# Performance work log

Hardware: AMD Instinct MI355X
Metric: run time of the kernel (lower is better)

The kernel has to match this reference:

```python
import jax, jax.numpy as jnp
from jax import lax
import numpy as np

D_MODEL = 1024
BATCH = 8
SEQ = 4096
DEPTH = 2

CTX_LEN = 256
GRID_W = 64
D_GROUP = D_MODEL // 4
HG_HEADS = 4
HG_DK = D_GROUP // HG_HEADS
HG_DV = D_GROUP // HG_HEADS
HG_CHUNK = 16
RET_HEADS = 4
RET_DK = D_GROUP // RET_HEADS
RET_DV = D_GROUP // RET_HEADS
RET_CHUNK = 64
ROPE_BASE = 10000.0
GDN_HEADS = 4
GDN_DK = D_GROUP // GDN_HEADS
GDN_DV = D_GROUP // GDN_HEADS
GDN_CHUNK = 64
CONV_K = 3
S5_GROUP = 16
S5_GROUPS = D_GROUP // S5_GROUP
S5_STATE = 64
D_FF = 4 * D_MODEL
N_MOD = 6
EPS = 1e-6
LB_FLOOR = 1e-30
IN_SIZES = (D_GROUP, D_GROUP, D_GROUP, 2 * D_GROUP,
            D_GROUP, D_GROUP, D_GROUP, D_GROUP,
            3 * D_GROUP, D_GROUP, 2 * GDN_HEADS, 2 * GDN_HEADS,
            D_GROUP)
D_IN = sum(IN_SIZES)


F32 = jnp.float32


def rmsnorm(x, g):
    xf = x.astype(F32)
    return xf * lax.rsqrt(jnp.mean(xf * xf, axis=-1, keepdims=True) + EPS) * g.astype(F32)


def split_heads(a, h):
    return a.reshape(a.shape[:-1] + (h, a.shape[-1] // h))


def flip_t(a):
    return jnp.flip(a, axis=1)


def to_chunks(a, c):
    b, t = a.shape[:2]
    a = a.reshape((b, t // c, c) + a.shape[2:])
    return jnp.moveaxis(a, (1, 3), (0, 2))


def from_chunks(a):
    a = jnp.moveaxis(a, (0, 2), (1, 3))
    return a.reshape((a.shape[0], a.shape[1] * a.shape[2]) + a.shape[3:])


def gated_head_norm(o, gate, g):
    y = o * lax.rsqrt(jnp.mean(o * o, axis=-1, keepdims=True) + EPS)
    if g is not None:
        y = y * g.astype(F32)
    return y.reshape(gate.shape) * jax.nn.silu(gate)


def l2norm(a):
    return a * lax.rsqrt(jnp.sum(a * a, axis=-1, keepdims=True) + EPS)


def bidirectional_prefix_scan(core, ctx_seq, lat_seq, par, s0):
    outs_c, outs_l = [], []
    for d in range(2):
        tf = (lambda a: a) if d == 0 else flip_t
        oc, s_ctx = core(tuple(tf(a) for a in ctx_seq[d]), par[d], s0)
        ol, _ = core(tuple(tf(a) for a in lat_seq[d]), par[d], s_ctx)
        outs_c.append(tf(oc))
        outs_l.append(tf(ol))
    return outs_c[0] + outs_c[1], outs_l[0] + outs_l[1]


def gla_chunked(seq, par, s0):
    q, v, log_f = seq
    k = -jnp.expm1(log_f)
    bsz, t, h, _ = q.shape
    c = HG_CHUNK
    q, k, v, b = (to_chunks(a, c) for a in (q, k, v, log_f))
    b = jnp.cumsum(b, axis=3)
    tri = jnp.tril(jnp.ones((c, c), bool))[:, :, None]
    diff = b[..., :, None, :] - b[..., None, :, :]
    decay = jnp.where(tri, jnp.exp(jnp.minimum(diff, 0.0)), 0.0)
    attn = jnp.einsum('nbhik,nbhjk,nbhijk->nbhij', q, k, decay)
    o_intra = jnp.einsum('nbhij,nbhjv->nbhiv', attn, v)
    q_dec = q * jnp.exp(b)
    k_dec = k * jnp.exp(b[..., -1:, :] - b)
    c_dec = jnp.exp(b[..., -1, :])
    kv = jnp.einsum('nbhjk,nbhjv->nbhkv', k_dec, v)

    def step(s, xs):
        kv_n, cd_n = xs
        return s * cd_n[..., None] + kv_n, s

    s_fin, s_prev = lax.scan(step, s0, (kv, c_dec))
    o = o_intra + jnp.einsum('nbhik,nbhkv->nbhiv', q_dec, s_prev)
    return from_chunks(o), s_fin


def forget_log(f_raw, lb):
    return jnp.logaddexp(jnp.log(jnp.maximum(lb, LB_FLOOR)) + jax.nn.log_sigmoid(-f_raw),
                         jax.nn.log_sigmoid(f_raw))


def hgrn2_mixer(pc, pl, lb, norm_g):
    def prep(p):
        q, i, g, f = p
        q = split_heads(jax.nn.silu(q), HG_HEADS) * HG_DK ** -0.5
        v = split_heads(i, HG_HEADS)
        f_dir = jnp.split(f, 2, axis=-1)
        seqs = tuple((q, v, split_heads(forget_log(f_dir[d], lb[d]), HG_HEADS)) for d in range(2))
        return seqs, g
    sc, gc = prep(pc)
    sl, gl = prep(pl)
    s0 = jnp.zeros((pc[0].shape[0], HG_HEADS, HG_DK, HG_DV), F32)
    oc, ol = bidirectional_prefix_scan(gla_chunked, sc, sl, ((), ()), s0)
    return gated_head_norm(oc, gc, norm_g), gated_head_norm(ol, gl, norm_g)


def rope(x, pos):
    half = x.shape[-1] // 2
    inv = ROPE_BASE ** (-jnp.arange(half, dtype=F32) / half)
    ang = pos.astype(F32)[:, None] * inv[None, :]
    cos = jnp.cos(ang)[None, :, None, :]
    sin = jnp.sin(ang)[None, :, None, :]
    x1, x2 = x[..., :half], x[..., half:]
    return jnp.concatenate([x1 * cos - x2 * sin, x1 * sin + x2 * cos], axis=-1)


def retention_chunked(seq, par, s0):
    q, k, v = seq
    (log_g,) = par
    c = RET_CHUNK
    q, k, v = (to_chunks(a, c) for a in (q, k, v))
    idx = jnp.arange(c, dtype=F32)
    lg = log_g[:, None]
    rel = idx[:, None] - idx[None, :]
    dmat = jnp.where(rel >= 0, jnp.exp(jnp.maximum(rel, 0.0)[None] * lg[..., None]), 0.0)
    attn = jnp.einsum('nbhik,nbhjk->nbhij', q, k) * dmat
    o_intra = jnp.einsum('nbhij,nbhjv->nbhiv', attn, v)
    q_dec = jnp.exp((idx + 1.0)[None, :] * lg)
    k_dec = jnp.exp((c - 1.0 - idx)[None, :] * lg)
    c_dec = jnp.exp(c * log_g)
    kv = jnp.einsum('nbhjk,hj,nbhjv->nbhkv', k, k_dec, v)

    def step(s, kv_n):
        return s * c_dec[:, None, None] + kv_n, s

    s_fin, s_prev = lax.scan(step, s0, kv)
    o = o_intra + jnp.einsum('nbhik,hi,nbhkv->nbhiv', q, q_dec, s_prev)
    return from_chunks(o), s_fin


def retention_mixer(pc, pl, log_gamma, pos_c, pos_l):
    def prep(p, pos):
        q, k, v, g = p
        q = rope(split_heads(q, RET_HEADS), pos)
        k = rope(split_heads(k, RET_HEADS), pos) * RET_DK ** -0.5
        s = (q, k, split_heads(v, RET_HEADS))
        return (s, s), g
    sc, gc = prep(pc, pos_c)
    sl, gl = prep(pl, pos_l)
    s0 = jnp.zeros((pc[0].shape[0], RET_HEADS, RET_DK, RET_DV), F32)
    par = ((log_gamma[0],), (log_gamma[1],))
    oc, ol = bidirectional_prefix_scan(retention_chunked, sc, sl, par, s0)
    return gated_head_norm(oc, gc, None), gated_head_norm(ol, gl, None)


def gated_delta_chunked(seq, par, s0):
    c = GDN_CHUNK
    q, k, v, log_a, beta = (to_chunks(a, c) for a in seq)
    dv = v.shape[-1]
    g = jnp.cumsum(log_a, axis=-1)
    tri = jnp.tril(jnp.ones((c, c), bool))
    strict = jnp.tril(jnp.ones((c, c), bool), -1)
    diff = g[..., :, None] - g[..., None, :]
    lmat = jnp.where(tri, jnp.exp(jnp.minimum(diff, 0.0)), 0.0)
    kb = k * beta[..., None]
    a_mat = jnp.where(strict, jnp.einsum('nbhik,nbhjk->nbhij', kb, k) * lmat, 0.0)
    rhs = jnp.concatenate([v * beta[..., None], kb * jnp.exp(g)[..., None]], axis=-1)
    uw = lax.linalg.triangular_solve(a_mat + jnp.eye(c, dtype=F32), rhs, left_side=True, lower=True)
    u, w = uw[..., :dv], uw[..., dv:]
    qk = jnp.where(tri, jnp.einsum('nbhik,nbhjk->nbhij', q, k) * lmat, 0.0)
    q_dec = q * jnp.exp(g)[..., None]
    k_dec = k * jnp.exp(g[..., -1:] - g)[..., None]
    c_dec = jnp.exp(g[..., -1])

    def step(s, xs):
        u_n, w_n, qk_n, qd_n, kd_n, cd_n = xs
        v_new = u_n - jnp.einsum('bhck,bhkv->bhcv', w_n, s)
        o_n = jnp.einsum('bhck,bhkv->bhcv', qd_n, s) + jnp.einsum('bhij,bhjv->bhiv', qk_n, v_new)
        s = s * cd_n[..., None, None] + jnp.einsum('bhck,bhcv->bhkv', kd_n, v_new)
        return s, o_n

    s_fin, o = lax.scan(step, s0, (u, w, qk, q_dec, k_dec, c_dec))
    return from_chunks(o), s_fin


def depthwise_conv2d(x, w):
    ch = x.shape[-1]
    return lax.conv_general_dilated(x, w[:, :, None, :], window_strides=(1, 1), padding='SAME',
                                    dimension_numbers=('NHWC', 'HWIO', 'NHWC'),
                                    feature_group_count=ch)


def gdn_mixer(pc, pl, rows, conv_w, a_log, dt_bias, norm_g):
    conv_w = conv_w.astype(F32)

    def prep(p, n_rows):
        qkv, g, a, b = p
        bsz, t, ch = qkv.shape
        grid = qkv.reshape(bsz, n_rows, t // n_rows, ch)
        qkv = jax.nn.silu(depthwise_conv2d(grid, conv_w)).reshape(bsz, t, ch)
        q, k, v = jnp.split(qkv, 3, axis=-1)
        q = l2norm(split_heads(q, GDN_HEADS)) * GDN_DK ** -0.5
        k = l2norm(split_heads(k, GDN_HEADS))
        v = split_heads(v, GDN_HEADS)
        a_dir = jnp.split(a, 2, axis=-1)
        b_dir = jnp.split(b, 2, axis=-1)
        seqs = tuple((q, k, v,
                      -jnp.exp(a_log[d]) * jax.nn.softplus(a_dir[d] + dt_bias[d]),
                      jax.nn.sigmoid(b_dir[d])) for d in range(2))
        return seqs, g
    sc, gc = prep(pc, 1)
    sl, gl = prep(pl, rows)
    s0 = jnp.zeros((pc[0].shape[0], GDN_HEADS, GDN_DK, GDN_DV), F32)
    oc, ol = bidirectional_prefix_scan(gated_delta_chunked, sc, sl, ((), ()), s0)
    return gated_head_norm(oc, gc, norm_g), gated_head_norm(ol, gl, norm_g)


def s5_core(seq, par, s0):
    (u,) = seq
    lam_re, lam_im, log_dt, b_re, b_im, c_re, c_im = par
    bsz, t, _ = u.shape
    ug = u.reshape(bsz, t, S5_GROUPS, S5_GROUP)
    dt = jnp.exp(log_dt)[:, None]
    mag = jnp.exp(lam_re * dt)
    ar, ai = mag * jnp.cos(lam_im * dt), mag * jnp.sin(lam_im * dt)
    den = lam_re * lam_re + lam_im * lam_im
    nr, ni = ar - 1.0, ai
    fr = (nr * lam_re + ni * lam_im) / den
    fi = (ni * lam_re - nr * lam_im) / den
    bbr = fr[..., None] * b_re - fi[..., None] * b_im
    bbi = fr[..., None] * b_im + fi[..., None] * b_re
    xr = jnp.einsum('gpc,btgc->tbgp', bbr, ug)
    xi = jnp.einsum('gpc,btgc->tbgp', bbi, ug)
    h0r, h0i = s0
    xr = xr.at[0].add(ar * h0r - ai * h0i)
    xi = xi.at[0].add(ar * h0i + ai * h0r)
    a_r = jnp.broadcast_to(ar, (t, 1) + ar.shape)
    a_i = jnp.broadcast_to(ai, (t, 1) + ai.shape)

    def combine(e1, e2):
        a1r, a1i, b1r, b1i = e1
        a2r, a2i, b2r, b2i = e2
# ... rest of the reference not shown
```

## Files before the change

### kernel.hip

```cpp
#include <hip/hip_runtime.h>
#include <hip/hip_cooperative_groups.h>
#include <cstdio>
#include <cstdint>
namespace cg = cooperative_groups;

#ifndef MK_MULTI
#define MK_MULTI 0
#endif
#ifndef CHAIN_DUP
#define CHAIN_DUP 0
#endif
#ifndef HG_DUP
#define HG_DUP 0
#endif

#define LAS __attribute__((address_space(3)))
typedef unsigned short bf16_t;
typedef short bf16x8 __attribute__((ext_vector_type(8)));
typedef float f32x4 __attribute__((ext_vector_type(4)));
typedef float f32x2 __attribute__((ext_vector_type(2)));
typedef unsigned u32x4 __attribute__((ext_vector_type(4)));
typedef unsigned u32x2 __attribute__((ext_vector_type(2)));

constexpr int NB = 8, TLAT = 4096, TCTX = 256, DM = 1024, DEPTH = 2, DG = 256, DIN = 3600, NZ = 3584, DFF = 4096;
constexpr int MCTX = NB * TCTX, MLAT = NB * TLAT, MALL = MCTX + MLAT;
constexpr int TSEQ = TCTX + TLAT;
constexpr float EPS = 1e-6f;
constexpr int ZC_HQ = 0, ZC_HI = 256, ZC_HG = 512, ZC_HF = 768, ZC_RQ = 1280, ZC_RK = 1536, ZC_RV = 1792, ZC_RG = 2048, ZC_GQKV = 2304, ZC_GG = 3072, ZC_SU = 3328;

constexpr size_t SZ_WIN = (size_t)NZ * DM * 2, SZ_WOUT = (size_t)DM * DM * 2, SZ_W1 = (size_t)DFF * DM * 2, SZ_W2 = (size_t)DM * DFF * 2, SZ_GLU = (size_t)DG * DG * 2, SZ_WAB = 16 * DM * 4;
constexpr size_t SZ_WL = SZ_WIN + SZ_WOUT + SZ_W1 + SZ_W2 + SZ_GLU + SZ_WAB;
constexpr size_t WS_W = 0;
constexpr size_t WS_MOD = WS_W + 2 * SZ_WL;
constexpr size_t WS_ROPE = WS_MOD + (size_t)2 * 9 * 6144 * 4;
constexpr size_t WS_LB = WS_ROPE + (size_t)TSEQ * 32 * 2 * 4;
constexpr size_t WS_S5P = WS_LB + 4096;
constexpr size_t WS_XC = WS_S5P + (size_t)2 * 2 * 16 * 64 * 34 * 4;
constexpr size_t WS_AB = WS_XC + (size_t)MCTX * DM * 4;
constexpr size_t WS_HB = WS_AB + (size_t)MALL * 16 * 4;
constexpr size_t WS_Z = WS_HB + (size_t)MALL * DM * 2;
constexpr size_t WS_OF = WS_Z + (size_t)MALL * NZ * 2;
constexpr size_t WS_OB = WS_OF + (size_t)MALL * DM * 2;
constexpr size_t WS_END = WS_OB + (size_t)MALL * DM * 2;
constexpr size_t WS_CTL = WS_END;
constexpr size_t CTL_BYTES = 16384;
constexpr size_t WS_TOTAL = WS_CTL + CTL_BYTES;
constexpr size_t WS_U = WS_Z;
static_assert(WS_U + (size_t)MALL * DFF * 2 <= WS_END, "U overlay");
static_assert(WS_MOD % 256 == 0 && WS_ROPE % 256 == 0 && WS_S5P % 256 == 0 && WS_XC % 256 == 0 && WS_AB % 256 == 0 && WS_HB % 256 == 0 && WS_Z % 256 == 0 && WS_OF % 256 == 0, "align");

constexpr int LDS_BYTES = 147456;
constexpr int NSP = 11, NPHASE = 2 + 2 * NSP;

struct Params {
    const float* in[30];
    float* out;
    unsigned char* ws;
    int ph_lo, ph_hi;
};
typedef const __attribute__((address_space(4))) Params* KP;
struct TC { int tid, bid, G; };

__device__ __forceinline__ unsigned f2bf(float f) { unsigned u = __builtin_bit_cast(unsigned, f); return (u + 0x7fffu + ((u >> 16) & 1u)) >> 16; }
typedef __bf16 bf16x2_t __attribute__((ext_vector_type(2)));
__device__ __forceinline__ unsigned pk2(float lo, float hi) { const f32x2 v = {lo, hi}; return __builtin_bit_cast(unsigned, __builtin_convertvector(v, bf16x2_t)); }
__device__ __forceinline__ float bflo(unsigned w) { return __builtin_bit_cast(float, w << 16); }
__device__ __forceinline__ float bfhi(unsigned w) { return __builtin_bit_cast(float, w & 0xffff0000u); }
__device__ __forceinline__ float wave_sum(float v) {
#pragma unroll
    for (int o = 1; o < 64; o <<= 1) v += __shfl_xor(v, o);
    return v;
}
__device__ __forceinline__ float quad_sum(float x) {
    x += __builtin_bit_cast(float, __builtin_amdgcn_mov_dpp(__builtin_bit_cast(int, x), 0xB1, 0xf, 0xf, true));
    x += __builtin_bit_cast(float, __builtin_amdgcn_mov_dpp(__builtin_bit_cast(int, x), 0x4E, 0xf, 0xf, true));
    return x;
}
__device__ __forceinline__ float sigmoidf_(float x) { return __builtin_amdgcn_rcpf(1.0f + __builtin_amdgcn_exp2f(-1.4426950408889634f * x)); }
__device__ __forceinline__ float siluf_(float x) { return x / (1.0f + __expf(-x)); }
__device__ __forceinline__ float gelu_tanh(float x) { const float u = 0.7978845608028654f * (x + 0.044715f * x * x * x); return 0.5f * x * (1.0f + tanhf(u)); }
__device__ __forceinline__ float reduce16(float (&p)[16], int lane) {
    bool b = (lane & 32) != 0;
#pragma unroll
    for (int i = 0; i < 8; ++i) { const float keep = b ? p[i + 8] : p[i], send = b ? p[i] : p[i + 8]; p[i] = keep + __shfl_xor(send, 32); }
    b = (lane & 16) != 0;
#pragma unroll
    for (int i = 0; i < 4; ++i) { const float keep = b ? p[i + 4] : p[i], send = b ? p[i] : p[i + 4]; p[i] = keep + __shfl_xor(send, 16); }
    b = (lane & 8) != 0;
#pragma unroll
    for (int i = 0; i < 2; ++i) { const float keep = b ? p[i + 2] : p[i], send = b ? p[i] : p[i + 2]; p[i] = keep + __shfl_xor(send, 8); }
    b = (lane & 4) != 0;
    { const float keep = b ? p[1] : p[0], send = b ? p[0] : p[1]; p[0] = keep + __shfl_xor(send, 4); }
    p[0] += __shfl_xor(p[0], 2); p[0] += __shfl_xor(p[0], 1);
    return p[0];
}
__device__ __forceinline__ int seq_row(int b, int d, int j) {
    if (j < TCTX) return b * TCTX + (d ? (TCTX - 1 - j) : j);
    const int t = j - TCTX; return MCTX + b * TLAT + (d ? (TLAT - 1 - t) : t);
}

__device__ __forceinline__ int seq_row0(int b, int d, int j0) { return __builtin_amdgcn_readfirstlane(seq_row(b, d, j0)); }

namespace pg8 {
constexpr int BM = 256, BK = 64, HALF = 128, HTB = HALF * BK * 2, STAGE_BYTES = 8 * HTB, NXCD = 8, WGM = 8;
__host__ __device__ __forceinline__ int lds_byte(int r, int c) { const int st = (r >> 4) * 2 + (c >> 5), rr = r & 15, cc = c & 31, ob = rr * 64 + cc * 2; return st * 1024 + (ob ^ (((ob >> 9) & 1) << 5)); }
__host__ __device__ __forceinline__ void stage_rc(int b, int& R, int& C) { const int st = b / 1024, sb = b % 1024, swz = sb ^ (((sb >> 9) & 1) << 5); R = (st >> 1) * 16 + swz / 64; C = (st & 1) * 32 + (swz % 64) / 2; }
__host__ __device__ __forceinline__ int perm32(int rho) { const int n = rho >> 4, i = rho & 15; return 8 * (i >> 2) + 4 * n + (i & 3); }
struct Unit { int pm, pn; };
struct Gemm { const bf16_t* A; const bf16_t* Bt; int M, N, K, lda; };
struct StaticOrder {
    int nM, nN, nwg, G, c;
    __device__ void init(int M, int N, int G_, int c_) { nM = M / BM; nN = N / BM; nwg = nM * nN; G = G_; c = c_; }
    __device__ bool next(int i, Unit& u) const {
        const long L = (long)i * G + c; if (L >= nwg) return false;
        int wgid = (int)L; { const int q = nwg / NXCD, r = nwg % NXCD, xcd = wgid % NXCD, off = wgid / NXCD; wgid = (xcd < r ? xcd * (q + 1) : r * (q + 1) + (xcd - r) * q) + off; }
        const int nig = WGM * nN, gid = wgid / nig, fm = gid * WGM, gsz = (nM - fm) < WGM ? (nM - fm) : WGM;
        u.pm = fm + ((wgid % nig) % gsz); u.pn = (wgid % nig) / gsz; return true;
    }
};
template <class Epi>
__device__ __forceinline__ void gemm_phase(const TC tc, LAS unsigned char* lds, const Gemm g, const StaticOrder& S, const Epi& E) {
    const int tid = tc.tid, wid = __builtin_amdgcn_readfirstlane(tid >> 6), lane = tid & 63, wr = wid >> 2, wc = wid & 3, fr = lane & 15, fq = lane >> 4;
    const int K = g.K, nt = K / BK, lda = g.lda;
    unsigned voffA[2], voffB[2];
#pragma unroll
    for (int i = 0; i < 2; ++i) { int R, C; stage_rc(tid * 16 + i * 8192, R, C); const int Rb = Epi::PERM ? ((R & ~31) + perm32(R & 31)) : R;
        voffA[i] = (unsigned)(R * lda + C) * 2u; voffB[i] = (unsigned)(Rb * K + C) * 2u; }
    const size_t kstep = (size_t)(BK * 2);
    const size_t hstepA = (size_t)HALF * lda * 2, hstepB = (size_t)HALF * K * 2;
    const size_t tstepA = 2 * hstepA, tstepB = 2 * hstepB;
    const unsigned ldsw = (unsigned)wid * 1024u;
    const int aoff = lds_byte(wr * 64 + fr, fq * 8), boff = lds_byte(wc * 32 + fr, fq * 8);
#define PG8_SA(b, h) (((b) * 2 + (h)) * HTB)
#define PG8_SB(b, h) ((4 + (b) * 2 + (h)) * HTB)
#define PG8_STAGE(bufoff, gbase, voff) do { _Pragma("unroll") for (int _i = 0; _i < 2; ++_i) \
        __builtin_amdgcn_global_load_lds((const unsigned*)((const char*)(gbase) + (voff)[_i]), (LAS unsigned*)(lds + (bufoff) + ldsw + _i * 8192), 16, 0, 0); } while (0)
#define PG8_LDA(dst, b, h) do { _Pragma("unroll") for (int m = 0; m < 4; ++m) _Pragma("unroll") for (int k = 0; k < 2; ++k) dst[m][k] = *(const LAS bf16x8*)(lds + PG8_SA(b, h) + aoff + m * 2048 + k * 1024); } while (0)
#define PG8_LDB(dst, b, h) do { _Pragma("unroll") for (int n = 0; n < 2; ++n) _Pragma("unroll") for (int k = 0; k < 2; ++k) dst[n][k] = *(const LAS bf16x8*)(lds + PG8_SB(b, h) + boff + n * 2048 + k * 1024); } while (0)
#define PG8_MMA(ai, bj, At, Bt) do { __builtin_amdgcn_s_setprio(1); _Pragma("unroll") for (int m = 0; m < 4; ++m) _Pragma("unroll") for (int n = 0; n < 2; ++n) _Pragma("unroll") for (int k = 0; k < 2; ++k) \
        acc[ai][bj][m][n] = __builtin_amdgcn_mfma_f32_16x16x32_bf16(Bt[n][k], At[m][k], acc[ai][bj][m][n], 0, 0, 0); __builtin_amdgcn_s_setprio(0); } while (0)
#define PG8_WAIT_V(n) asm volatile("s_waitcnt vmcnt(" #n ")" ::: "memory")
#define PG8_WAIT_L(n) asm volatile("s_waitcnt lgkmcnt(" #n ")" ::: "memory")
#define PG8_BAR __builtin_amdgcn_s_barrier()
#define PG8_SCHED __builtin_amdgcn_sched_barrier(0)
    Unit cur, nxt; int ui = 0;
    if (!S.next(0, cur)) return;
    f32x4 acc[2][2][4][2];
#pragma unroll
    for (int a = 0; a < 2; ++a)
#pragma unroll
        for (int b = 0; b < 2; ++b)
#pragma unroll
            for (int m = 0; m < 4; ++m)
#pragma unroll
                for (int n = 0; n < 2; ++n) acc[a][b][m][n] = (f32x4){0.f, 0.f, 0.f, 0.f};
    bf16x8 At[4][2], B0[2][2], B1[2][2];
    const char* cA = (const char*)g.A + (size_t)cur.pm * tstepA; const char* cB = (const char*)g.Bt + (size_t)cur.pn * tstepB;
    PG8_STAGE(PG8_SB(0, 0), cB, voffB); PG8_STAGE(PG8_SB(0, 1), cB + hstepB, voffB); PG8_STAGE(PG8_SA(0, 0), cA, voffA); PG8_STAGE(PG8_SA(0, 1), cA + hstepA, voffA);
    if (wr == 1) PG8_BAR;
    PG8_WAIT_V(2); PG8_BAR;
    PG8_STAGE(PG8_SB(1, 0), cB + kstep, voffB); PG8_STAGE(PG8_SA(1, 0), cA + kstep, voffA); PG8_STAGE(PG8_SB(1, 1), cB + hstepB + kstep, voffB);
    PG8_WAIT_V(6); PG8_BAR;
    for (;;) {
        const bool has_next = S.next(ui + 1, nxt);
        const char* nA = has_next ? (const char*)g.A + (size_t)nxt.pm * tstepA : cA; const char* nB = has_next ? (const char*)g.Bt + (size_t)nxt.pn * tstepB : cB;
        for (int t = 0; t < nt; t += 2) {
            const bool last = (t == nt - 2);
            const char* a1 = cA + (size_t)(t + 1) * kstep;
            const char* a2 = last ? nA : cA + (size_t)(t + 2) * kstep; const char* b2 = last ? nB : cB + (size_t)(t + 2) * kstep;
            const char* a3 = a2 + kstep; const char* b3 = b2 + kstep;
            PG8_LDB(B0, 0, 0); PG8_LDB(B1, 0, 1); PG8_SCHED; PG8_LDA(At, 0, 0); PG8_STAGE(PG8_SA(1, 1), a1 + hstepA, voffA);
            PG8_WAIT_V(8); PG8_WAIT_L(0); PG8_BAR; PG8_MMA(0, 0, At, B0); PG8_MMA(0, 1, At, B1); PG8_BAR; PG8_SCHED;
            PG8_LDA(At, 0, 1); PG8_STAGE(PG8_SB(0, 0), b2, voffB); PG8_STAGE(PG8_SB(0, 1), b2 + hstepB, voffB); PG8_STAGE(PG8_SA(0, 0), a2, voffA);
            PG8_WAIT_V(8); PG8_WAIT_L(0); PG8_BAR; PG8_MMA(1, 0, At, B0); PG8_MMA(1, 1, At, B1); PG8_BAR; PG8_SCHED;
            PG8_LDB(B0, 1, 0); PG8_LDB(B1, 1, 1); PG8_SCHED; PG8_LDA(At, 1, 0); PG8_STAGE(PG8_SA(0, 1), a2 + hstepA, voffA);
            PG8_WAIT_V(8); PG8_WAIT_L(0); PG8_BAR; PG8_MMA(0, 0, At, B0); PG8_MMA(0, 1, At, B1); PG8_BAR; PG8_SCHED;
            PG8_LDA(At, 1, 1); PG8_STAGE(PG8_SB(1, 0), b3, voffB); PG8_STAGE(PG8_SB(1, 1), b3 + hstepB, voffB); PG8_STAGE(PG8_SA(1, 0), a3, voffA);
            PG8_WAIT_V(8); PG8_WAIT_L(0); PG8_BAR; PG8_MMA(1, 0, At, B0); PG8_MMA(1, 1, At, B1); PG8_BAR; PG8_SCHED;
        }
        if (wr == 0) PG8_BAR;
        E(acc, cur, wr, wc, fr, fq);
        if (!has_next) break;
#pragma unroll
        for (int a = 0; a < 2; ++a)
#pragma unroll
            for (int b = 0; b < 2; ++b)
#pragma unroll
                for (int m = 0; m < 4; ++m)
#pragma unroll
                    for (int n = 0; n < 2; ++n) acc[a][b][m][n] = (f32x4){0.f, 0.f, 0.f, 0.f};
        cur = nxt; cA = nA; cB = nB; ++ui;
        if (wr == 1) PG8_BAR;
    }
    PG8_WAIT_V(0);
    PG8_BAR;
#undef PG8_SA
#undef PG8_SB
#undef PG8_STAGE
#undef PG8_LDA
#undef PG8_LDB
#undef PG8_MMA
#undef PG8_WAIT_V
#undef PG8_WAIT_L
#undef PG8_BAR
#undef PG8_SCHED
}

template <int ACT> struct EpiBf {
    static constexpr bool PERM = true;
    bf16_t* O; int ldc;
    __device__ __forceinline__ void operator()(const f32x4 (&acc)[2][2][4][2], const Unit& u, int wr, int wc, int fr, int fq) const {
        const int row0 = u.pm * BM + wr * 64 + fr, col0 = u.pn * BM + wc * 32 + 8 * fq;
#pragma unroll
        for (int ai = 0; ai < 2; ++ai)
#pragma unroll
            for (int m = 0; m < 4; ++m) { bf16_t* rowp = O + (size_t)(row0 + ai * HALF + m * 16) * ldc + col0;
#pragma unroll
                for (int bj = 0; bj < 2; ++bj) { f32x4 v0 = acc[ai][bj][m][0], v1 = acc[ai][bj][m][1];
                    if (ACT == 1) {
#pragma unroll
                        for (int e = 0; e < 4; ++e) { const float a = fmaxf(v0[e], 0.f), b = fmaxf(v1[e], 0.f); v0[e] = a * a; v1[e] = b * b; } }
                    u32x4 w; w.x = pk2(v0[0], v0[1]); w.y = pk2(v0[2], v0[3]); w.z = pk2(v1[0], v1[1]); w.w = pk2(v1[2], v1[3]);
                    *(u32x4*)(rowp + bj * HALF) = w; } }
    }
};
struct EpiRes {
    static constexpr bool PERM = false;
    const float* in_lat; const float* in_ctx; float* out_lat; float* out_ctx; const float* gate; int pm_off;
    __device__ __forceinline__ void operator()(const f32x4 (&acc)[2][2][4][2], const Unit& u, int wr, int wc, int fr, int fq) const {
        const int gpm = u.pm + pm_off;
        const float* rin; float* rout; int v;
        if (gpm < 8) { rin = in_ctx + (size_t)gpm * 256 * DM; rout = out_ctx + (size_t)gpm * 256 * DM; v = 8; }
        else { rin = in_lat + (size_t)(gpm - 8) * 256 * DM; rout = out_lat + (size_t)(gpm - 8) * 256 * DM; v = (gpm - 8) >> 4; }
        const int col0 = u.pn * BM + wc * 32 + 4 * fq;
        const float* gp = gate + (size_t)v * 6144 + col0;
        f32x4 gv[2][2];
#pragma unroll
        for (int bj = 0; bj < 2; ++bj)
#pragma unroll
            for (int n = 0; n < 2; ++n) gv[bj][n] = *(const f32x4*)(gp + bj * HALF + n * 16);
#pragma unroll
        for (int ai = 0; ai < 2; ++ai)
#pragma unroll
            for (int m = 0; m < 4; ++m) { const size_t off = (size_t)(ai * HALF + wr * 64 + m * 16 + fr) * DM + col0;
#pragma unroll
                for (int bj = 0; bj < 2; ++bj)
#pragma unroll
                    for (int n = 0; n < 2; ++n) { const f32x4 x = *(const f32x4*)(rin + off + bj * HALF + n * 16); *(f32x4*)(rout + off + bj * HALF + n * 16) = x + gv[bj][n] * acc[ai][bj][m][n]; }
                asm volatile("" ::: "memory"); }
    }
};
}

__device__ __forceinline__ void transpose_item(const float* W, int ldw, int c0, int K, bf16_t* WT, int nblk, LAS float* scr, int item, int lane) {
    const int kb = item / nblk, nb = item % nblk, k0 = 64 * kb, n0 = 32 * nb;
#pragma unroll 8
    for (int i = 0; i < 32; ++i) { const int kk = 2 * i + (lane >> 5); scr[kk * 33 + (lane & 31)] = W[(size_t)(k0 + kk) * ldw + c0 + n0 + (lane & 31)]; }
    asm volatile("s_waitcnt lgkmcnt(0)" ::: "memory");
    const int c = lane & 7;
#pragma unroll
    for (int j = 0; j < 4; ++j) { const int n = (lane >> 3) + 8 * j; const LAS float* s = scr + (8 * c) * 33 + n;
        u32x4 o; o.x = pk2(s[0 * 33], s[1 * 33]); o.y = pk2(s[2 * 33], s[3 * 33]); o.z = pk2(s[4 * 33], s[5 * 33]); o.w = pk2(s[6 * 33], s[7 * 33]);
        *(u32x4*)(WT + (size_t)(n0 + n) * K + k0 + 8 * c) = o; }
    asm volatile("s_waitcnt lgkmcnt(0)" ::: "memory");
}

__device__ __forceinline__ void phase_prologue(const TC tc, KP P, LAS unsigned char* lds) {
    const int tid = tc.tid, lane = tid & 63, wave = tid >> 6;
    const int G = tc.G, gw = tc.bid * 8 + wave, NGW = G * 8;
    unsigned char* ws = P->ws;
    {
        LAS float* scr = (LAS float*)(lds + wave * 8704);
        constexpr int I_IN_A = 16 * 104, I_IN_B = 16 * 8, I_OUT = 16 * 32, I_1 = 16 * 128, I_2 = 64 * 32, I_G = 4 * 8;
        constexpr int I_L = I_IN_A + I_IN_B + I_OUT + I_1 + I_2 + I_G;
        for (int it = gw; it < 2 * I_L; it += NGW) {
            const int l = it / I_L; int r = it % I_L;
            unsigned char* wl = ws + WS_W + (size_t)l * SZ_WL;
            bf16_t* win = (bf16_t*)wl; bf16_t* wout = (bf16_t*)(wl + SZ_WIN); bf16_t* w1 = (bf16_t*)(wl + SZ_WIN + SZ_WOUT); bf16_t* w2 = (bf16_t*)(wl + SZ_WIN + SZ_WOUT + SZ_W1);
            bf16_t* wg = (bf16_t*)(wl + SZ_WIN + SZ_WOUT + SZ_W1 + SZ_W2);
            if (r < I_IN_A) { transpose_item(P->in[8] + (size_t)l * DM * DIN, DIN, 0, DM, win, 104, scr, r, lane); continue; } r -= I_IN_A;
            if (r < I_IN_B) { transpose_item(P->in[8] + (size_t)l * DM * DIN, DIN, 3344, DM, win + (size_t)3328 * DM, 8, scr, r, lane); continue; } r -= I_IN_B;
            if (r < I_OUT) { transpose_item(P->in[26] + (size_t)l * DM * DM, DM, 0, DM, wout, 32, scr, r, lane); continue; } r -= I_OUT;
            if (r < I_1) { transpose_item(P->in[27] + (size_t)l * DM * DFF, DFF, 0, DM, w1, 128, scr, r, lane); continue; } r -= I_1;
            if (r < I_2) { transpose_item(P->in[28] + (size_t)l * DFF * DM, DM, 0, DFF, w2, 32, scr, r, lane); continue; } r -= I_2;
            transpose_item(P->in[24] + (size_t)l * DG * DG, DG, 0, DG, wg, 8, scr, r, lane);
        }
    }
    const int gt = tc.bid * 512 + tid, NGT = G * 512;
    for (int i = gt; i < 2 * 16 * DM; i += NGT) { const int l = i / (16 * DM), c = (i / DM) % 16, k = i % DM;
        ((float*)(ws + WS_W + (size_t)l * SZ_WL + SZ_WL - SZ_WAB))[c * DM + k] = P->in[8][(size_t)l * DM * DIN + (size_t)k * DIN + 3328 + c]; }
    for (int i = gt; i < TSEQ * 32; i += NGT) { const int pos = i >> 5, f = i & 31;
        const float inv = powf(10000.0f, -(float)f / 32.0f); const float ang = (float)pos * inv; float s, c; sincosf(ang, &s, &c);
        ((f32x2*)(ws + WS_ROPE))[i] = (f32x2){c, s}; }
    for (int i = gt; i < 2 * DG; i += NGT) { const float a = P->in[9][i], b = P->in[9][2 * DG + i]; const float mx = fmaxf(a, b), ea = expf(a - mx), eb = expf(b - mx);
        float* lb = (float*)(ws + WS_LB); lb[i] = 0.f; lb[2 * DG + i] = eb / (ea + eb); }
    for (int i = gt; i < 2 * 2 * 16 * 64; i += NGT) { const int p = i & 63, g = (i >> 6) & 15, d = (i >> 10) & 1, l = i >> 11;
        const float lr = P->in[16][i], li = P->in[17][i]; const float dt = expf(P->in[18][(l * 2 + d) * 16 + g]);
        const float mag = expf(lr * dt); float sn, cs; sincosf(li * dt, &sn, &cs); const float ar = mag * cs, ai = mag * sn;
        const float den = lr * lr + li * li, nr = ar - 1.0f, ni = ai; const float fr = (nr * lr + ni * li) / den, fi = (ni * lr - nr * li) / den;
        float* o = (float*)(ws + WS_S5P) + (size_t)i * 34; o[0] = ar; o[1] = ai;
        const float* bre = P->in[19] + ((size_t)(l * 16 + g) * 64 + p) * 16; const float* bim = P->in[20] + ((size_t)(l * 16 + g) * 64 + p) * 16;
        for (int c = 0; c < 16; ++c) { o[2 + c] = fr * bre[c] - fi * bim[c]; o[18 + c] = fr * bim[c] + fi * bre[c]; } }
    __syncthreads();
    {
        LAS float* sc = (LAS float*)lds;
        LAS float* red = (LAS float*)(lds + 36864);
        for (int i = tid; i < 9 * DM; i += 512) { const int v = i >> 10, k = i & 1023; const float x = v < 8 ? P->in[1][v * DM + k] : P->in[3][k]; sc[i] = siluf_(x); }
        __syncthreads();
        for (int item = tc.bid; item < 2 * 96; item += G) {
            const int l = item / 96, cg0 = (item % 96) * 64;
            const int c4 = (tid & 15) * 4, kl = tid >> 4;
            const float* W = P->in[4] + (size_t)l * DM * 6144 + cg0 + c4;
            f32x4 a[9];
#pragma unroll
            for (int v = 0; v < 9; ++v) a[v] = (f32x4){0.f, 0.f, 0.f, 0.f};
            for (int k = kl; k < DM; k += 32) { const f32x4 w = *(const f32x4*)(W + (size_t)k * 6144);
#pragma unroll
                for (int v = 0; v < 9; ++v) a[v] += w * sc[v * DM + k]; }
#pragma unroll
            for (int v = 0; v < 9; ++v) *(LAS f32x4*)(red + kl * 576 + v * 64 + c4) = a[v];
            __syncthreads();
            for (int o = tid; o < 576; o += 512) { float s = 0.f; for (int q = 0; q < 32; ++q) s += red[q * 576 + o];
                const int v = o >> 6, c = cg0 + (o & 63);
                ((float*)(ws + WS_MOD))[((size_t)l * 9 + v) * 6144 + c] = s + P->in[5][l * 6144 + c]; }
            __syncthreads();
        }
    }
}

__device__ __forceinline__ void phase_norm(const TC tc, KP P, LAS unsigned char* lds, int l, int which, const float* src_lat, const float* src_ctx, int r0, bool do_ab) {
    const int tid = tc.tid, lane = tid & 63, wave = tid >> 6;
    const int gw = tc.bid * 8 + wave, NGW = tc.G * 8;
    unsigned char* ws = P->ws;
    LAS float* wab = (LAS float*)lds;
    if (do_ab) { const float* src = (const float*)(ws + WS_W + (size_t)l * SZ_WL + SZ_WL - SZ_WAB);
        for (int i = tid; i < 16 * DM / 4; i += 512) ((LAS f32x4*)wab)[i] = ((const f32x4*)src)[i];
        __syncthreads(); }
    const float* gvec = P->in[which ? 7 : 6] + l * DM;
    const float* mod = (const float*)(ws + WS_MOD) + (size_t)l * 9 * 6144;
    bf16_t* H = (bf16_t*)(ws + WS_HB);
    float* AB = (float*)(ws + WS_AB);
    const int per = (MALL - r0 + NGW - 1) / NGW, rbeg = r0 + gw * per, rend = (rbeg + per < MALL) ? rbeg + per : MALL;
    int vcur = -1; f32x4 gs[4], sh[4], x[4], nx[4];
    auto rowptr = [&](int r) -> const float* { return r < MCTX ? src_ctx + (size_t)r * DM : src_lat + (size_t)(r - MCTX) * DM; };
    if (rbeg < rend) {
#pragma unroll
        for (int j = 0; j < 4; ++j) nx[j] = ((const f32x4*)rowptr(rbeg))[j * 64 + lane]; }
    for (int r = rbeg; r < rend; ++r) {
        const int v = r < MCTX ? 8 : (r - MCTX) >> 12;
#pragma unroll
        for (int j = 0; j < 4; ++j) x[j] = nx[j];
        if (r + 1 < rend) {
#pragma unroll
            for (int j = 0; j < 4; ++j) nx[j] = ((const f32x4*)rowptr(r + 1))[j * 64 + lane]; }
        if (v != vcur) { vcur = v;
            const float* shp = mod + (size_t)v * 6144 + (which ? 3 : 0) * DM; const float* scl = mod + (size_t)v * 6144 + (which ? 4 : 1) * DM;
#pragma unroll
            for (int j = 0; j < 4; ++j) { gs[j] = ((const f32x4*)gvec)[j * 64 + lane] * (1.0f + ((const f32x4*)scl)[j * 64 + lane]); sh[j] = ((const f32x4*)shp)[j * 64 + lane]; } }
        float ss = 0.f;
#pragma unroll
        for (int j = 0; j < 4; ++j) ss += (x[j].x * x[j].x + x[j].y * x[j].y) + (x[j].z * x[j].z + x[j].w * x[j].w);
        const float rstd = rsqrtf(wave_sum(ss) * (1.0f / DM) + EPS);
#pragma unroll
        for (int j = 0; j < 4; ++j) { x[j] = x[j] * rstd * gs[j] + sh[j];
            u32x2 w; w.x = pk2(x[j].x, x[j].y); w.y = pk2(x[j].z, x[j].w);
            ((u32x2*)(H + (size_t)r * DM))[j * 64 + lane] = w; }
        if (do_ab) {
#pragma unroll 1
            for (int cq = 0; cq < 4; ++cq) {
                float p[4];
#pragma unroll
                for (int c = 0; c < 4; ++c) { float a = 0.f;
#pragma unroll
                    for (int j = 0; j < 4; ++j) { const f32x4 w = *(const LAS f32x4*)(wab + (cq * 4 + c) * DM + (j * 64 + lane) * 4); a += (x[j].x * w.x + x[j].y * w.y) + (x[j].z * w.z + x[j].w * w.w); }
                    p[c] = a; }
                bool bb = (lane & 32) != 0;
                { const float k0 = bb ? p[2] : p[0], s0 = bb ? p[0] : p[2], k1 = bb ? p[3] : p[1], s1 = bb ? p[1] : p[3]; p[0] = k0 + __shfl_xor(s0, 32); p[1] = k1 + __shfl_xor(s1, 32); }
                bb = (lane & 16) != 0;
                { const float k0 = bb ? p[1] : p[0], s0 = bb ? p[0] : p[1]; p[0] = k0 + __shfl_xor(s0, 16); }
                float tot = p[0];
                tot += __shfl_xor(tot, 8); tot += __shfl_xor(tot, 4); tot += __shfl_xor(tot, 2); tot += __shfl_xor(tot, 1);
                if ((lane & 15) == 0) { const int c = cq * 4 + 2 * ((lane >> 5) & 1) + ((lane >> 4) & 1);
                    float o;
                    if (c < 8) { const int d = c >> 2, h = c & 3; const float xx = tot + P->in[14][(l * 2 + d) * 4 + h]; const float sp = xx > 20.f ? xx : log1pf(expf(xx));
                        o = -expf(P->in[13][(l * 2 + d) * 4 + h]) * sp; }
                    else o = 1.0f / (1.0f + expf(-tot));
                    AB[(size_t)r * 16 + c] = o; }
            }
        }
    }
}

__device__ __forceinline__ void phase_mixpre(const TC tc, KP P, int l) {
    const int tid = tc.tid, lane = tid & 63, wave = tid >> 6;
    const int gw = tc.bid * 8 + wave, NGW = tc.G * 8;
    unsigned char* ws = P->ws;
    bf16_t* Z = (bf16_t*)(ws + WS_Z);
    bf16_t* QC = (bf16_t*)(ws + WS_HB);
    const float* lb = (const float*)(ws + WS_LB) + l * 2 * DG;
    const f32x2* rope = (const f32x2*)(ws + WS_ROPE);
    const float* cw = P->in[12] + (size_t)l * 9 * 768;
    f32x4 cwr[27];
#pragma unroll
    for (int i = 0; i < 27; ++i) cwr[i] = *(const f32x4*)(cw + (i / 3) * 768 + (i % 3) * 256 + lane * 4);
    for (int r = gw; r < MALL; r += NGW) {
        bf16_t* zr = Z + (size_t)r * NZ;
        int pos, b, s; bool isctx = r < MCTX;
// ... 764 lines not shown
        const unsigned old = xb_add(&bar[XB_XSUB(x)], 1u);
        const unsigned gen = old / nloc;
        if (old + 1u == (gen + 1u) * nloc) {
            __builtin_amdgcn_fence(__ATOMIC_RELEASE, "agent");
            asm volatile("s_waitcnt vmcnt(0)" ::: "memory");
            const unsigned og = xb_add(&bar[XB_TOP], 1u);
            const unsigned tg = og / nx;
            if (og + 1u == (tg + 1u) * nx) xb_add(&bar[XB_TOPGEN], 1u);
            else XB_SPIN(xb_ld(&bar[XB_TOPGEN]) == tg, bar);
            __builtin_amdgcn_fence(__ATOMIC_ACQUIRE, "agent");
            xb_add(&bar[XB_XGEN(x)], 1u);
            asm volatile("s_waitcnt vmcnt(0)" ::: "memory");
        } else {
            XB_SPIN(xb_ld(&bar[XB_XGEN(x)]) == gen, bar);
            __builtin_amdgcn_fence(__ATOMIC_ACQUIRE, "agent");
            asm volatile("s_waitcnt vmcnt(0)" ::: "memory");
        }
    }
    __syncthreads();
}

__global__ void __launch_bounds__(512, 2) mega(Params Pk) {
    extern __shared__ __attribute__((aligned(16))) unsigned char lds_raw[];
    LAS unsigned char* lds = (LAS unsigned char*)lds_raw;
    cg::grid_group grid = cg::this_grid();
    volatile LAS unsigned* bst = (volatile LAS unsigned*)(lds + LDS_BYTES - 64);
    if (threadIdx.x < 16) bst[threadIdx.x] = 0u;
    __syncthreads();
    if (threadIdx.x == 0) (void)xb_add((unsigned*)(Pk.ws + WS_CTL) + XB_XCNT(xb_xcc_id()), 1u);
#ifndef PROBE_DUP
#define PROBE_DUP 0
#endif
    for (int phx = Pk.ph_lo * 2; phx < Pk.ph_hi * 2; ++phx) {
        const int ph = phx >> 1;
        if (phx & 1) { if (!(PROBE_DUP && ph >= 1 && ph < NPHASE - 1 && ((PROBE_DUP >> ((ph - 1) % NSP)) & 1))) continue; xcd_barrier((unsigned*)(Pk.ws + WS_CTL), bst, threadIdx.x, gridDim.x); }
        KP P = (KP)__builtin_amdgcn_kernarg_segment_ptr();
        asm volatile("" : "+s"(P));
        TC tc; tc.tid = threadIdx.x; tc.bid = blockIdx.x; tc.G = gridDim.x;
        asm volatile("" : "+v"(tc.tid)); asm volatile("" : "+s"(tc.bid)); asm volatile("" : "+s"(tc.G));
        unsigned char* ws = P->ws;
#ifndef PHMASK
#define PHMASK 0xFFFF
#endif
        if (ph == 0) { if (PHMASK & 1) phase_prologue(tc, P, lds); }
        else if (ph == NPHASE - 1) { if (PHMASK & 2) phase_final(tc, P); }
        else {
            const int l = (ph - 1) / NSP, sp = (ph - 1) % NSP;
            const int pm_off = (l == DEPTH - 1) ? 8 : 0, r0 = pm_off * 256, Mrows = MALL - r0;
#define WL(off) ((const bf16_t*)(ws + WS_W + (size_t)l * SZ_WL + (off)))
#define HB_ ((bf16_t*)(ws + WS_HB))
#define XC_ ((float*)(ws + WS_XC))
#define MODL ((const float*)(ws + WS_MOD) + (size_t)l * 9 * 6144)
            switch (sp) {
            case 0: if (PHMASK & (1 << 2)) phase_norm(tc, P, lds, l, 0, (l == 0) ? P->in[0] : (const float*)P->out, (l == 0) ? P->in[2] : (const float*)XC_, 0, true); break;
            case 1: if (PHMASK & (1 << 3)) { pg8::Gemm g{HB_, WL(0), MALL, NZ, DM, DM}; pg8::StaticOrder S; S.init(MALL, NZ, tc.G, tc.bid); pg8::EpiBf<0> E{(bf16_t*)(ws + WS_Z), NZ}; pg8::gemm_phase(tc, lds, g, S, E); } break;
            case 2: if (PHMASK & (1 << 4)) phase_mixpre(tc, P, l); break;
            case 3: if (PHMASK & (1 << 5)) { if (CHAIN_NEW & 4) phase_gdnpre(tc, P, lds, l); } break;
            case 4: if (PHMASK & (1 << 6)) phase_mixscan(tc, P, lds, l); break;
            case 5: if (PHMASK & (1 << 7)) phase_combine(tc, P, l, r0); break;
            case 6: if (PHMASK & (1 << 8)) phase_glu(tc, P, lds, l, r0); break;
            case 7: if (PHMASK & (1 << 9)) { pg8::Gemm g{HB_ + (size_t)r0 * DM, WL(SZ_WIN), Mrows, DM, DM, DM}; pg8::StaticOrder S; S.init(Mrows, DM, tc.G, tc.bid);
                      pg8::EpiRes E{(l == 0) ? P->in[0] : (const float*)P->out, (l == 0) ? P->in[2] : (const float*)XC_, P->out, XC_, MODL + 2 * DM, pm_off}; pg8::gemm_phase(tc, lds, g, S, E); } break;
            case 8: if (PHMASK & (1 << 10)) phase_norm(tc, P, lds, l, 1, P->out, XC_, r0, false); break;
            case 9: if (PHMASK & (1 << 11)) { pg8::Gemm g{HB_ + (size_t)r0 * DM, WL(SZ_WIN + SZ_WOUT), Mrows, DFF, DM, DM}; pg8::StaticOrder S; S.init(Mrows, DFF, tc.G, tc.bid); pg8::EpiBf<1> E{(bf16_t*)(ws + WS_U) + (size_t)r0 * DFF, DFF}; pg8::gemm_phase(tc, lds, g, S, E); } break;
            case 10: if (PHMASK & (1 << 12)) { pg8::Gemm g{(const bf16_t*)(ws + WS_U) + (size_t)r0 * DFF, WL(SZ_WIN + SZ_WOUT + SZ_W1), Mrows, DM, DFF, DFF}; pg8::StaticOrder S; S.init(Mrows, DM, tc.G, tc.bid);
                      pg8::EpiRes E{P->out, XC_, P->out, XC_, MODL + 5 * DM, pm_off}; pg8::gemm_phase(tc, lds, g, S, E); } break;
            }
        }
        if (ph + 1 < Pk.ph_hi) { if (ph == Pk.ph_lo) grid.sync(); else xcd_barrier((unsigned*)(P->ws + WS_CTL), bst, tc.tid, (unsigned)tc.G); }
    }
}

extern "C" void kernel_launch(void* const* d_in, const int* in_sizes, int n_in, void* d_out, int out_size, void* d_ws, size_t ws_size, hipStream_t stream) {
    static int grid = 0;
    if (grid == 0) {
        if (n_in != 30 || in_sizes[0] != MLAT * DM || out_size != MLAT * DM || ws_size < WS_TOTAL) {
            fprintf(stderr, "kernel_launch: unexpected shapes: n_in %d in0 %d out %d ws %zu (need %zu)\n", n_in, n_in > 0 ? in_sizes[0] : -1, out_size, ws_size, (size_t)WS_TOTAL); grid = -1; return; }
        int dev = 0, cus = 0, per_cu = 0;
        hipGetDevice(&dev); hipDeviceGetAttribute(&cus, hipDeviceAttributeMultiprocessorCount, dev);
        if (hipFuncSetAttribute((const void*)mega, hipFuncAttributeMaxDynamicSharedMemorySize, LDS_BYTES) != hipSuccess) { fprintf(stderr, "kernel_launch: hipFuncSetAttribute failed\n"); grid = -1; return; }
        if (hipOccupancyMaxActiveBlocksPerMultiprocessor(&per_cu, (const void*)mega, 512, LDS_BYTES) != hipSuccess || per_cu < 1) { fprintf(stderr, "kernel_launch: occupancy query failed (%d)\n", per_cu); (void)hipGetLastError(); per_cu = 1; }
        grid = cus * 1;
        if (per_cu < 1) grid = -1;
    }
    if (grid < 0) return;
    if (hipMemsetAsync((char*)d_ws + WS_CTL, 0, CTL_BYTES, stream) != hipSuccess) { fprintf(stderr, "kernel_launch: memset failed\n"); return; }
    Params p{};
    for (int i = 0; i < 30; ++i) p.in[i] = (const float*)d_in[i];
    p.out = (float*)d_out; p.ws = (unsigned char*)d_ws;
#if MK_MULTI
    for (int ph = 0; ph < NPHASE; ++ph) { p.ph_lo = ph; p.ph_hi = ph + 1; hipLaunchKernelGGL(mega, dim3(grid), dim3(512), LDS_BYTES, stream, p); }
#else
    p.ph_lo = 0; p.ph_hi = NPHASE;
    void* args[] = {&p};
    hipError_t e = hipLaunchCooperativeKernel((const void*)mega, dim3(grid), dim3(512), args, LDS_BYTES, stream);
    if (e != hipSuccess) fprintf(stderr, "cooperative launch failed: %s (grid %d)\n", hipGetErrorString(e), grid);
#endif
}
```

Measured before the change: 3.573 ms.

## Split-K the context rows of layer-0 MLP down-projection and fold reduction into next norm

For the first layer's MLP down-projection, latent tiles run as usual while the context tiles are split eight ways along K. Each split writes fp32 partials to a workspace slab, and the following layer's input norm sums the slabs and applies the residual gate before normalizing context rows. This aims to remove the tail imbalance where a few long-K context tiles idle most workgroups. It adds extra slab traffic and an extra block barrier in the norm phase. Separately, wave_sum is rewritten to use DPP row operations plus a readlane instead of xor shuffles.

```diff
diff --git a/kernel.hip b/kernel.hip
--- a/kernel.hip
+++ b/kernel.hip
@@ -67,9 +67,12 @@
 __device__ __forceinline__ float bflo(unsigned w) { return __builtin_bit_cast(float, w << 16); }
 __device__ __forceinline__ float bfhi(unsigned w) { return __builtin_bit_cast(float, w & 0xffff0000u); }
 __device__ __forceinline__ float wave_sum(float v) {
-#pragma unroll
-    for (int o = 1; o < 64; o <<= 1) v += __shfl_xor(v, o);
-    return v;
+#define WS_DPP(ctrl, rmask, bc) v += __builtin_bit_cast(float, __builtin_amdgcn_update_dpp(0, __builtin_bit_cast(int, v), ctrl, rmask, 0xf, bc))
+    WS_DPP(0x111, 0xf, true); WS_DPP(0x112, 0xf, true); WS_DPP(0x114, 0xf, true); WS_DPP(0x118, 0xf, true);
+    WS_DPP(0x142, 0xa, false);
+    WS_DPP(0x143, 0xc, false);
+#undef WS_DPP
+    return __builtin_bit_cast(float, __builtin_amdgcn_readlane(__builtin_bit_cast(int, v), 63));
 }
 __device__ __forceinline__ float quad_sum(float x) {
     x += __builtin_bit_cast(float, __builtin_amdgcn_mov_dpp(__builtin_bit_cast(int, x), 0xB1, 0xf, 0xf, true));
@@ -106,7 +109,7 @@
 __host__ __device__ __forceinline__ int lds_byte(int r, int c) { const int st = (r >> 4) * 2 + (c >> 5), rr = r & 15, cc = c & 31, ob = rr * 64 + cc * 2; return st * 1024 + (ob ^ (((ob >> 9) & 1) << 5)); }
 __host__ __device__ __forceinline__ void stage_rc(int b, int& R, int& C) { const int st = b / 1024, sb = b % 1024, swz = sb ^ (((sb >> 9) & 1) << 5); R = (st >> 1) * 16 + swz / 64; C = (st & 1) * 32 + (swz % 64) / 2; }
 __host__ __device__ __forceinline__ int perm32(int rho) { const int n = rho >> 4, i = rho & 15; return 8 * (i >> 2) + 4 * n + (i & 3); }
-struct Unit { int pm, pn; };
+struct Unit { int pm, pn, k0, nt, split; };
 struct Gemm { const bf16_t* A; const bf16_t* Bt; int M, N, K, lda; };
 struct StaticOrder {
     int nM, nN, nwg, G, c;
@@ -115,13 +118,27 @@
         const long L = (long)i * G + c; if (L >= nwg) return false;
         int wgid = (int)L; { const int q = nwg / NXCD, r = nwg % NXCD, xcd = wgid % NXCD, off = wgid / NXCD; wgid = (xcd < r ? xcd * (q + 1) : r * (q + 1) + (xcd - r) * q) + off; }
         const int nig = WGM * nN, gid = wgid / nig, fm = gid * WGM, gsz = (nM - fm) < WGM ? (nM - fm) : WGM;
-        u.pm = fm + ((wgid % nig) % gsz); u.pn = (wgid % nig) / gsz; return true;
-    }
+        u.pm = fm + ((wgid % nig) % gsz); u.pn = (wgid % nig) / gsz; u.k0 = 0; u.nt = KT; u.split = 0; return true;
+    }
+    int KT;
 };
-template <class Epi>
-__device__ __forceinline__ void gemm_phase(const TC tc, LAS unsigned char* lds, const Gemm g, const StaticOrder& S, const Epi& E) {
+struct SplitOrder {
+    StaticOrder base; int G, c, KT;
+    __device__ void init(int N, int K, int G_, int c_) { base.init(MLAT, N, G_, c_); base.KT = K / BK; G = G_; c = c_; KT = K / BK; }
+    __device__ bool next(int i, Unit& u) const {
+        const int L = i * G + c;
+        if (L < base.nwg) { base.next(i, u); u.pm += 8; return true; }
+        const int idx = L - base.nwg; if (idx >= 256) return false;
+#ifdef SPLIT_OFF
+        if (idx >= 32) return false; u.pm = idx >> 2; u.pn = idx & 3; u.k0 = 0; u.nt = KT; u.split = 0; return true;
+#endif
+        const int ks = idx & 7, tile = idx >> 3; u.pm = tile >> 2; u.pn = tile & 3; u.k0 = ks * (KT / 8) * BK; u.nt = KT / 8; u.split = ks + 1; return true;
+    }
+};
+template <class Epi, class Sched>
+__device__ __forceinline__ void gemm_phase(const TC tc, LAS unsigned char* lds, const Gemm g, const Sched& S, const Epi& E) {
     const int tid = tc.tid, wid = __builtin_amdgcn_readfirstlane(tid >> 6), lane = tid & 63, wr = wid >> 2, wc = wid & 3, fr = lane & 15, fq = lane >> 4;
-    const int K = g.K, nt = K / BK, lda = g.lda;
+    const int K = g.K, lda = g.lda;
     unsigned voffA[2], voffB[2];
 #pragma unroll
     for (int i = 0; i < 2; ++i) { int R, C; stage_rc(tid * 16 + i * 8192, R, C); const int Rb = Epi::PERM ? ((R & ~31) + perm32(R & 31)) : R;
@@ -155,7 +172,7 @@
 #pragma unroll
                 for (int n = 0; n < 2; ++n) acc[a][b][m][n] = (f32x4){0.f, 0.f, 0.f, 0.f};
     bf16x8 At[4][2], B0[2][2], B1[2][2];
-    const char* cA = (const char*)g.A + (size_t)cur.pm * tstepA; const char* cB = (const char*)g.Bt + (size_t)cur.pn * tstepB;
+    const char* cA = (const char*)g.A + (size_t)cur.pm * tstepA + (size_t)cur.k0 * 2; const char* cB = (const char*)g.Bt + (size_t)cur.pn * tstepB + (size_t)cur.k0 * 2;
     PG8_STAGE(PG8_SB(0, 0), cB, voffB); PG8_STAGE(PG8_SB(0, 1), cB + hstepB, voffB); PG8_STAGE(PG8_SA(0, 0), cA, voffA); PG8_STAGE(PG8_SA(0, 1), cA + hstepA, voffA);
     if (wr == 1) PG8_BAR;
     PG8_WAIT_V(2); PG8_BAR;
@@ -163,7 +180,8 @@
     PG8_WAIT_V(6); PG8_BAR;
     for (;;) {
         const bool has_next = S.next(ui + 1, nxt);
-        const char* nA = has_next ? (const char*)g.A + (size_t)nxt.pm * tstepA : cA; const char* nB = has_next ? (const char*)g.Bt + (size_t)nxt.pn * tstepB : cB;
+        const char* nA = has_next ? (const char*)g.A + (size_t)nxt.pm * tstepA + (size_t)nxt.k0 * 2 : cA; const char* nB = has_next ? (const char*)g.Bt + (size_t)nxt.pn * tstepB + (size_t)nxt.k0 * 2 : cB;
+        const int nt = cur.nt;
         for (int t = 0; t < nt; t += 2) {
             const bool last = (t == nt - 2);
             const char* a1 = cA + (size_t)(t + 1) * kstep;
@@ -227,7 +245,21 @@
 struct EpiRes {
     static constexpr bool PERM = false;
     const float* in_lat; const float* in_ctx; float* out_lat; float* out_ctx; const float* gate; int pm_off;
+    float* slab;
     __device__ __forceinline__ void operator()(const f32x4 (&acc)[2][2][4][2], const Unit& u, int wr, int wc, int fr, int fq) const {
+        if (u.split) {
+            float* sp = slab + ((size_t)(u.split - 1) * MCTX + (size_t)u.pm * 256) * DM + u.pn * BM + wc * 32 + 4 * fq;
+#pragma unroll
+            for (int ai = 0; ai < 2; ++ai)
+#pragma unroll
+                for (int m = 0; m < 4; ++m) { int fr2 = fr; asm volatile("" : "+v"(fr2)); float* rp = sp + (size_t)(ai * HALF + wr * 64 + m * 16 + fr2) * DM;
+#pragma unroll
+                    for (int bj = 0; bj < 2; ++bj)
+#pragma unroll
+                        for (int n = 0; n < 2; ++n) *(f32x4*)(rp + bj * HALF + n * 16) = acc[ai][bj][m][n];
+                    asm volatile("" ::: "memory"); }
+            return;
+        }
         const int gpm = u.pm + pm_off;
         const float* rin; float* rout; int v;
         if (gpm < 8) { rin = in_ctx + (size_t)gpm * 256 * DM; rout = out_ctx + (size_t)gpm * 256 * DM; v = 8; }
@@ -328,7 +360,7 @@
     }
 }
 
-__device__ __forceinline__ void phase_norm(const TC tc, KP P, LAS unsigned char* lds, int l, int which, const float* src_lat, const float* src_ctx, int r0, bool do_ab) {
+__device__ __forceinline__ void phase_norm(const TC tc, KP P, LAS unsigned char* lds, int l, int which, const float* src_lat, const float* src_ctx, int r0, bool do_ab, const float* slab = nullptr, const float* slabgate = nullptr, int r1 = MALL) {
     const int tid = tc.tid, lane = tid & 63, wave = tid >> 6;
     const int gw = tc.bid * 8 + wave, NGW = tc.G * 8;
     unsigned char* ws = P->ws;
@@ -340,7 +372,7 @@
     const float* mod = (const float*)(ws + WS_MOD) + (size_t)l * 9 * 6144;
     bf16_t* H = (bf16_t*)(ws + WS_HB);
     float* AB = (float*)(ws + WS_AB);
-    const int per = (MALL - r0 + NGW - 1) / NGW, rbeg = r0 + gw * per, rend = (rbeg + per < MALL) ? rbeg + per : MALL;
+    const int per = (r1 - r0 + NGW - 1) / NGW, rbeg = r0 + gw * per, rend = (rbeg + per < r1) ? rbeg + per : r1;
     int vcur = -1; f32x4 gs[4], sh[4], x[4], nx[4];
     auto rowptr = [&](int r) -> const float* { return r < MCTX ? src_ctx + (size_t)r * DM : src_lat + (size_t)(r - MCTX) * DM; };
     if (rbeg < rend) {
@@ -353,6 +385,16 @@
         if (r + 1 < rend) {
 #pragma unroll
             for (int j = 0; j < 4; ++j) nx[j] = ((const f32x4*)rowptr(r + 1))[j * 64 + lane]; }
+#ifdef SPLIT_OFF
+        if (false) {
+#else
+        if (slab && r < MCTX) {
+#endif
+#pragma unroll
+            for (int j = 0; j < 4; ++j) { f32x4 sacc = ((const f32x4*)(slab + (size_t)r * DM))[j * 64 + lane];
+#pragma unroll
+                for (int ks = 1; ks < 8; ++ks) sacc += ((const f32x4*)(slab + ((size_t)ks * MCTX + r) * DM))[j * 64 + lane];
+                x[j] += ((const f32x4*)slabgate)[j * 64 + lane] * sacc; } }
         if (v != vcur) { vcur = v;
             const float* shp = mod + (size_t)v * 6144 + (which ? 3 : 0) * DM; const float* scl = mod + (size_t)v * 6144 + (which ? 4 : 1) * DM;
 #pragma unroll
@@ -1223,19 +1265,31 @@
 #define XC_ ((float*)(ws + WS_XC))
 #define MODL ((const float*)(ws + WS_MOD) + (size_t)l * 9 * 6144)
             switch (sp) {
-            case 0: if (PHMASK & (1 << 2)) phase_norm(tc, P, lds, l, 0, (l == 0) ? P->in[0] : (const float*)P->out, (l == 0) ? P->in[2] : (const float*)XC_, 0, true); break;
-            case 1: if (PHMASK & (1 << 3)) { pg8::Gemm g{HB_, WL(0), MALL, NZ, DM, DM}; pg8::StaticOrder S; S.init(MALL, NZ, tc.G, tc.bid); pg8::EpiBf<0> E{(bf16_t*)(ws + WS_Z), NZ}; pg8::gemm_phase(tc, lds, g, S, E); } break;
+            case 0: if (PHMASK & (1 << 2)) {
+#pragma unroll 1
+                      for (int part = (l == 0) ? 1 : 0; part < 2; ++part) {
+                          const bool cpart = (l != 0) && part == 0;
+                          phase_norm(tc, P, lds, l, 0, (l == 0) ? P->in[0] : (const float*)P->out, (l == 0) ? P->in[2] : (const float*)XC_, (l != 0 && part == 1) ? MCTX : 0, true,
+                                     cpart ? (const float*)(ws + WS_OB) : (const float*)nullptr, (const float*)(ws + WS_MOD) + (size_t)8 * 6144 + 5 * DM, cpart ? MCTX : MALL);
+                          __syncthreads(); } } break;
+            case 1: if (PHMASK & (1 << 3)) { pg8::Gemm g{HB_, WL(0), MALL, NZ, DM, DM}; pg8::StaticOrder S; S.init(MALL, NZ, tc.G, tc.bid); S.KT = DM / 64; pg8::EpiBf<0> E{(bf16_t*)(ws + WS_Z), NZ}; pg8::gemm_phase(tc, lds, g, S, E); } break;
             case 2: if (PHMASK & (1 << 4)) phase_mixpre(tc, P, l); break;
             case 3: if (PHMASK & (1 << 5)) { if (CHAIN_NEW & 4) phase_gdnpre(tc, P, lds, l); } break;
             case 4: if (PHMASK & (1 << 6)) phase_mixscan(tc, P, lds, l); break;
             case 5: if (PHMASK & (1 << 7)) phase_combine(tc, P, l, r0); break;
             case 6: if (PHMASK & (1 << 8)) phase_glu(tc, P, lds, l, r0); break;
-            case 7: if (PHMASK & (1 << 9)) { pg8::Gemm g{HB_ + (size_t)r0 * DM, WL(SZ_WIN), Mrows, DM, DM, DM}; pg8::StaticOrder S; S.init(Mrows, DM, tc.G, tc.bid);
-                      pg8::EpiRes E{(l == 0) ? P->in[0] : (const float*)P->out, (l == 0) ? P->in[2] : (const float*)XC_, P->out, XC_, MODL + 2 * DM, pm_off}; pg8::gemm_phase(tc, lds, g, S, E); } break;
+            case 7: if (PHMASK & (1 << 9)) { pg8::Gemm g{HB_ + (size_t)r0 * DM, WL(SZ_WIN), Mrows, DM, DM, DM}; pg8::StaticOrder S; S.init(Mrows, DM, tc.G, tc.bid); S.KT = DM / 64;
+                      pg8::EpiRes E{(l == 0) ? P->in[0] : (const float*)P->out, (l == 0) ? P->in[2] : (const float*)XC_, P->out, XC_, MODL + 2 * DM, pm_off, nullptr}; pg8::gemm_phase(tc, lds, g, S, E); } break;
             case 8: if (PHMASK & (1 << 10)) phase_norm(tc, P, lds, l, 1, P->out, XC_, r0, false); break;
-            case 9: if (PHMASK & (1 << 11)) { pg8::Gemm g{HB_ + (size_t)r0 * DM, WL(SZ_WIN + SZ_WOUT), Mrows, DFF, DM, DM}; pg8::StaticOrder S; S.init(Mrows, DFF, tc.G, tc.bid); pg8::EpiBf<1> E{(bf16_t*)(ws + WS_U) + (size_t)r0 * DFF, DFF}; pg8::gemm_phase(tc, lds, g, S, E); } break;
-            case 10: if (PHMASK & (1 << 12)) { pg8::Gemm g{(const bf16_t*)(ws + WS_U) + (size_t)r0 * DFF, WL(SZ_WIN + SZ_WOUT + SZ_W1), Mrows, DM, DFF, DFF}; pg8::StaticOrder S; S.init(Mrows, DM, tc.G, tc.bid);
-                      pg8::EpiRes E{P->out, XC_, P->out, XC_, MODL + 5 * DM, pm_off}; pg8::gemm_phase(tc, lds, g, S, E); } break;
+            case 9: if (PHMASK & (1 << 11)) { pg8::Gemm g{HB_ + (size_t)r0 * DM, WL(SZ_WIN + SZ_WOUT), Mrows, DFF, DM, DM}; pg8::StaticOrder S; S.init(Mrows, DFF, tc.G, tc.bid); S.KT = DM / 64; pg8::EpiBf<1> E{(bf16_t*)(ws + WS_U) + (size_t)r0 * DFF, DFF}; pg8::gemm_phase(tc, lds, g, S, E); } break;
+            case 10: if (PHMASK & (1 << 12)) {
+                      if (l == 0) {
+                          pg8::Gemm g{(const bf16_t*)(ws + WS_U), WL(SZ_WIN + SZ_WOUT + SZ_W1), MALL, DM, DFF, DFF}; pg8::SplitOrder S; S.init(DM, DFF, tc.G, tc.bid);
+                          pg8::EpiRes E{P->out, XC_, P->out, XC_, MODL + 5 * DM, 0, (float*)(ws + WS_OB)}; pg8::gemm_phase(tc, lds, g, S, E);
+                      } else {
+                          pg8::Gemm g{(const bf16_t*)(ws + WS_U) + (size_t)r0 * DFF, WL(SZ_WIN + SZ_WOUT + SZ_W1), Mrows, DM, DFF, DFF}; pg8::StaticOrder S; S.init(Mrows, DM, tc.G, tc.bid); S.KT = DFF / 64;
+                          pg8::EpiRes E{P->out, XC_, P->out, XC_, MODL + 5 * DM, pm_off, nullptr}; pg8::gemm_phase(tc, lds, g, S, E); }
+                  } break;
             }
         }
         if (ph + 1 < Pk.ph_hi) { if (ph == Pk.ph_lo) grid.sync(); else xcd_barrier((unsigned*)(P->ws + WS_CTL), bst, tc.tid, (unsigned)tc.G); }
```

Result: no change. 3.556 ms (-0.5%).
